# Kernel tuning notes

Hardware: AMD Instinct MI355X
Metric: run time of the kernel (lower is better)

## Reference

```python
"""Four post-norm (DeepNorm) layers of a chunk-causal hybrid streaming encoder trunk.

Each layer: x -> LN(alpha*x + W_o[ sig(g_a)*up_a(HGRN2(x)) + sig(g_b)*up_b(S5(x)) ])
            x -> LN(alpha*x + PEER(x))
Input  x: (BATCH, SEQ, D_MODEL) float32.
Output  : (BATCH, SEQ, D_MODEL).
"""
import math
import jax, jax.numpy as jnp
from jax import lax
import numpy as np

D_MODEL = 2048
BATCH = 1
SEQ = 8192
DEPTH = 4

CHUNK = 64
A_HEADS = 8
A_KDIM = 128
A_VDIM = 128
A_KWIDTH = A_HEADS * A_KDIM
A_VWIDTH = A_HEADS * A_VDIM
B_GROUPS = 64
B_GROUP_CH = 16
B_STATE = 64
B_WIDTH = B_GROUPS * B_GROUP_CH
S5_DT_MIN = 1e-3
S5_DT_MAX = 1e-1
S5_EIG_CLIP = -1e-4
IN_SIZES = (A_KWIDTH, A_KWIDTH, A_VWIDTH, A_VWIDTH, B_WIDTH, D_MODEL, D_MODEL)
IN_COLS = sum(IN_SIZES)
IN_SPLITS = tuple(int(v) for v in np.cumsum(IN_SIZES)[:-1])
P_HEADS = 8
P_QDIM = 256
P_HALF = P_QDIM // 2
P_NKEYS = 128
P_NEXP = P_NKEYS * P_NKEYS
P_TOPK = 16
P_BLOCK = 128
ALPHA = (2.0 * DEPTH) ** 0.25
BETA = (8.0 * DEPTH) ** -0.25
LN_EPS = 1e-5
RMS_EPS = 1e-6


def layer_norm(x, g, b):
    xf = x.astype(jnp.float32)
    mu = jnp.mean(xf, axis=-1, keepdims=True)
    var = jnp.mean(jnp.square(xf - mu), axis=-1, keepdims=True)
    y = (xf - mu) * lax.rsqrt(var + LN_EPS) * g.astype(jnp.float32) + b.astype(jnp.float32)
    return y.astype(x.dtype)


def hgrn2_lower_bounds(lb_logits):
    p = jax.nn.softmax(lb_logits.astype(jnp.float32), axis=0)
    c = jnp.cumsum(p, axis=0)
    return c - c[0:1]


def hgrn2_mixer(q, fz, i, g, lb, norm_g):
    bsz, L, _ = q.shape
    nc = L // CHUNK
    f32 = jnp.float32
    q = q.astype(f32); fz = fz.astype(f32); i = i.astype(f32)
    logf = jnp.logaddexp(jnp.log(lb), jnp.log1p(-lb) + jax.nn.log_sigmoid(fz))
    k = -jnp.expm1(logf)

    def to_chunks(t, d):
        return jnp.moveaxis(t.reshape(bsz, nc, CHUNK, A_HEADS, d), 1, 0)

    qc = to_chunks(q, A_KDIM)
    kc = to_chunks(k, A_KDIM)
    vc = to_chunks(i, A_VDIM)
    bc = jnp.cumsum(to_chunks(logf, A_KDIM), axis=2)
    mask = jnp.tril(jnp.ones((CHUNK, CHUNK), dtype=bool))[None, :, :, None, None]

    def step(S, inp):
        qq, kk, vv, bb = inp
        b_last = bb[:, -1]
        o_inter = jnp.einsum('bthd,bhdv->bthv', qq * jnp.exp(bb), S)
        diff = bb[:, :, None] - bb[:, None, :]
        decay = jnp.exp(jnp.where(mask, diff, -jnp.inf))
        att = jnp.sum(qq[:, :, None] * kk[:, None, :] * decay, axis=-1)
        o_intra = jnp.einsum('btsh,bshv->bthv', att, vv)
        k_tail = kk * jnp.exp(b_last[:, None] - bb)
        S = jnp.exp(b_last)[..., None] * S + jnp.einsum('bshd,bshv->bhdv', k_tail, vv)
        return S, o_inter + o_intra

    S0 = jnp.zeros((bsz, A_HEADS, A_KDIM, A_VDIM), f32)
    _, o = lax.scan(step, S0, (qc, kc, vc, bc))
    o = jnp.moveaxis(o, 0, 1).reshape(bsz, L, A_HEADS, A_VDIM)
    o = o * lax.rsqrt(jnp.mean(jnp.square(o), axis=-1, keepdims=True) + RMS_EPS)
    o = o * norm_g.astype(f32).reshape(A_HEADS, A_VDIM)
    o = o.reshape(bsz, L, A_VWIDTH) * jax.nn.sigmoid(g.astype(f32))
    return o


def _complex_affine_combine(e1, e2):
    a1r, a1i, b1r, b1i = e1
    a2r, a2i, b2r, b2i = e2
    ar = a2r * a1r - a2i * a1i
    ai = a2r * a1i + a2i * a1r
    br = a2r * b1r - a2i * b1i + b2r
    bi = a2r * b1i + a2i * b1r + b2i
    return ar, ai, br, bi


def s5_mixer(u, lam_re, lam_im, log_step, b_re, b_im, c_re, c_im, d, w_glu):
    bsz, L, _ = u.shape
    f32 = jnp.float32
    uf = u.astype(f32).reshape(bsz, L, B_GROUPS, B_GROUP_CH)
    lr = jnp.minimum(lam_re.astype(f32), S5_EIG_CLIP)
    li = lam_im.astype(f32)
    dt = jnp.exp(log_step.astype(f32))[:, None]
    mag = jnp.exp(lr * dt)
    ar = mag * jnp.cos(li * dt)
    ai = mag * jnp.sin(li * dt)
    den = lr * lr + li * li
    nr = ar - 1.0
    zr = (nr * lr + ai * li) / den
    zi = (ai * lr - nr * li) / den
    br_, bi_ = b_re.astype(f32), b_im.astype(f32)
    bbr = zr[..., None] * br_ - zi[..., None] * bi_
    bbi = zr[..., None] * bi_ + zi[..., None] * br_
    bur = jnp.einsum('blgn,gpn->blgp', uf, bbr)
    bui = jnp.einsum('blgn,gpn->blgp', uf, bbi)
    a_r = jnp.broadcast_to(ar, bur.shape)
    a_i = jnp.broadcast_to(ai, bui.shape)
    _, _, xr, xi = lax.associative_scan(_complex_affine_combine, (a_r, a_i, bur, bui), axis=1)
    y = (jnp.einsum('blgp,gnp->blgn', xr, c_re.astype(f32))
         - jnp.einsum('blgp,gnp->blgn', xi, c_im.astype(f32))
         + d.astype(f32) * uf)
    y = jax.nn.gelu(y).reshape(bsz, L, B_WIDTH)
    h = y @ w_glu.astype(f32)
    return h[..., :B_WIDTH] * jax.nn.sigmoid(h[..., B_WIDTH:])


def peer_ffn(x, w_q, keys, u_tab, v_tab):
    bsz, L, _ = x.shape
    f32 = jnp.float32
    q = (x @ w_q).astype(f32).reshape(bsz, L, P_HEADS, P_QDIM)
    kf = keys.astype(f32)
    s1 = jnp.einsum('blhd,hnd->blhn', q[..., :P_HALF], kf[:, 0])
    s2 = jnp.einsum('blhd,hnd->blhn', q[..., P_HALF:], kf[:, 1])
    v1, i1 = lax.top_k(s1, P_TOPK)
    v2, i2 = lax.top_k(s2, P_TOPK)
    cand = (v1[..., :, None] + v2[..., None, :]).reshape(bsz, L, P_HEADS, P_TOPK * P_TOPK)
    cid = (i1[..., :, None] * P_NKEYS + i2[..., None, :]).reshape(bsz, L, P_HEADS, P_TOPK * P_TOPK)
    vals, pos = lax.top_k(cand, P_TOPK)
    eid = jnp.take_along_axis(cid, pos, axis=-1)
    gate = jax.nn.softmax(vals, axis=-1).astype(x.dtype)
    nb = L // P_BLOCK

    def blocks(t):
        return jnp.moveaxis(t.reshape((bsz, nb, P_BLOCK) + t.shape[2:]), 1, 0)

    def block_fn(args):
        xb, eb, gb = args
        ue = jnp.take(u_tab, eb, axis=0)
        ve = jnp.take(v_tab, eb, axis=0)
        act = jax.nn.gelu(jnp.einsum('btd,bthkd->bthk', xb, ue)) * gb
        return jnp.einsum('bthk,bthkd->btd', act, ve).astype(x.dtype)

    y = lax.map(block_fn, (blocks(x), blocks(eid), blocks(gate)))
    return jnp.moveaxis(y, 0, 1).reshape(bsz, L, D_MODEL)


def setup_inputs(seed: int = 0) -> dict:
    key = jax.random.key(seed)
    ks = jax.random.split(key, 24)
    f32 = jnp.float32
    nrm = lambda k, s, sc: jax.random.normal(k, s, f32) * sc
    n_idx = jnp.arange(B_STATE, dtype=f32) * math.pi
    return {
        'x': nrm(ks[0], (BATCH, SEQ, D_MODEL), 1.0),
        'w_in': nrm(ks[1], (DEPTH, D_MODEL, IN_COLS), D_MODEL ** -0.5),
        'hgrn_lb_logits': nrm(ks[2], (DEPTH, A_KWIDTH), 0.1),
        'hgrn_norm_g': 1.0 + nrm(ks[3], (DEPTH, A_VWIDTH), 0.02),
        's5_lambda_re': -0.5 + nrm(ks[4], (DEPTH, B_GROUPS, B_STATE), 0.01),
        's5_lambda_im': n_idx + nrm(ks[5], (DEPTH, B_GROUPS, B_STATE), 0.01),
        's5_log_step': jax.random.uniform(ks[6], (DEPTH, B_GROUPS), f32, math.log(S5_DT_MIN), math.log(S5_DT_MAX)),
        's5_b_re': nrm(ks[7], (DEPTH, B_GROUPS, B_STATE, B_GROUP_CH), (2.0 * B_GROUP_CH) ** -0.5),
        's5_b_im': nrm(ks[8], (DEPTH, B_GROUPS, B_STATE, B_GROUP_CH), (2.0 * B_GROUP_CH) ** -0.5),
        's5_c_re': nrm(ks[9], (DEPTH, B_GROUPS, B_GROUP_CH, B_STATE), (2.0 * B_STATE) ** -0.5),
        's5_c_im': nrm(ks[10], (DEPTH, B_GROUPS, B_GROUP_CH, B_STATE), (2.0 * B_STATE) ** -0.5),
        's5_d': nrm(ks[11], (DEPTH, B_GROUPS, B_GROUP_CH), 1.0),
        's5_w_glu': nrm(ks[12], (DEPTH, B_WIDTH, 2 * B_WIDTH), B_WIDTH ** -0.5),
        'w_up_a': nrm(ks[13], (DEPTH, A_VWIDTH, D_MODEL), BETA * A_VWIDTH ** -0.5),
        'w_up_b': nrm(ks[14], (DEPTH, B_WIDTH, D_MODEL), BETA * B_WIDTH ** -0.5),
        'w_o': nrm(ks[15], (DEPTH, D_MODEL, D_MODEL), BETA * D_MODEL ** -0.5),
        'ln1_g': 1.0 + nrm(ks[16], (DEPTH, D_MODEL), 0.02),
        'ln1_b': nrm(ks[17], (DEPTH, D_MODEL), 0.02),
        'peer_w_q': nrm(ks[18], (DEPTH, D_MODEL, P_HEADS * P_QDIM), D_MODEL ** -0.5),
        'peer_keys': nrm(ks[19], (DEPTH, P_HEADS, 2, P_NKEYS, P_HALF), P_HALF ** -0.5),
        'peer_u': nrm(ks[20], (DEPTH, P_NEXP, D_MODEL), D_MODEL ** -0.5),
        'peer_v': nrm(ks[21], (DEPTH, P_NEXP, D_MODEL), BETA * D_MODEL ** -0.5),
        'ln2_g': 1.0 + nrm(ks[22], (DEPTH, D_MODEL), 0.02),
        'ln2_b': nrm(ks[23], (DEPTH, D_MODEL), 0.02),
    }


def reference(x, w_in, hgrn_lb_logits, hgrn_norm_g, s5_lambda_re, s5_lambda_im, s5_log_step,
              s5_b_re, s5_b_im, s5_c_re, s5_c_im, s5_d, s5_w_glu, w_up_a, w_up_b, w_o,
              ln1_g, ln1_b, peer_w_q, peer_keys, peer_u, peer_v, ln2_g, ln2_b):
    lbs = hgrn2_lower_bounds(hgrn_lb_logits)
    for l in range(DEPTH):
        proj = x @ w_in[l]
        qa, fa, ia, ga, ub, gate_a, gate_b = jnp.split(proj, IN_SPLITS, axis=-1)
        oa = hgrn2_mixer(qa, fa, ia, ga, lbs[l], hgrn_norm_g[l]).astype(x.dtype)
        ob = s5_mixer(ub, s5_lambda_re[l], s5_lambda_im[l], s5_log_step[l], s5_b_re[l], s5_b_im[l],
                      s5_c_re[l], s5_c_im[l], s5_d[l], s5_w_glu[l]).astype(x.dtype)
        merged = (jax.nn.sigmoid(gate_a) * (oa @ w_up_a[l])
                  + jax.nn.sigmoid(gate_b) * (ob @ w_up_b[l]))
        x = layer_norm(ALPHA * x + merged @ w_o[l], ln1_g[l], ln1_b[l])
        y = peer_ffn(x, peer_w_q[l], peer_keys[l], peer_u[l], peer_v[l])
        x = layer_norm(ALPHA * x + y, ln2_g[l], ln2_b[l])
    return x
```

## Files before the change

### kernel.hip

```cpp
#include <hip/hip_runtime.h>
#include <cstdio>
#include <cstdint>

#define LAS __attribute__((address_space(3)))
#define GAS __attribute__((address_space(1)))
typedef unsigned short bf16;
typedef unsigned v4u __attribute__((ext_vector_type(4)));
typedef unsigned v2u __attribute__((ext_vector_type(2)));
typedef float f32x4 __attribute__((ext_vector_type(4)));
typedef float f32x2 __attribute__((ext_vector_type(2)));
typedef short bf16x8 __attribute__((ext_vector_type(8)));
typedef short s16x4 __attribute__((ext_vector_type(4)));

#ifndef ONE_LAUNCH
#define ONE_LAUNCH 1
#endif

constexpr int T = 8192, D = 2048, DEPTH = 4, NIN = 9216;
constexpr int AW = 1024;
constexpr int NCH = 128;
constexpr float ALPHA = 1.6817928305074290f;
constexpr float LN_EPS = 1e-5f, RMS_EPS = 1e-6f;
constexpr int NEXP = 16384;
constexpr int LP = 160;
// ... 15 lines not shown
constexpr size_t WS_PM   = WS_KMAT + 9 * MiB;
constexpr size_t WS_E    = WS_PM + 64 * MiB;
constexpr size_t WS_X32  = WS_E + 64 * MiB;
constexpr size_t WS_X1   = WS_X32 + 64 * MiB;
constexpr size_t WS_XB   = WS_X1 + 64 * MiB;
constexpr size_t WS_Q    = WS_XB + 32 * MiB;
constexpr size_t WS_KK   = WS_Q + 16 * MiB;
constexpr size_t WS_V    = WS_KK + 16 * MiB;
constexpr size_t WS_SG   = WS_V + 16 * MiB;
constexpr size_t WS_UB   = WS_SG + 16 * MiB;
constexpr size_t WS_LOGF = WS_UB + 16 * MiB;
constexpr size_t WS_GR   = WS_LOGF + 32 * MiB;
constexpr size_t WS_GB   = WS_GR + 32 * MiB;
constexpr size_t WS_U    = WS_GB + 32 * MiB;
constexpr size_t WS_SP   = WS_U + 64 * MiB;
constexpr size_t WS_BL   = WS_SP + 32 * MiB;
constexpr size_t WS_XLOC = WS_BL + 1 * MiB;
constexpr size_t WS_XS   = WS_XLOC + 4 * MiB;
constexpr size_t WS_OAB  = WS_XS + 4 * MiB;
constexpr size_t WS_YB   = WS_OAB + 32 * MiB;
constexpr size_t WS_MG   = WS_YB + 16 * MiB;
constexpr size_t WS_R    = WS_MG + 32 * MiB;
constexpr size_t WS_SC   = WS_R + 64 * MiB;
constexpr size_t WS_TBU  = WS_SC + 64 * MiB;
constexpr size_t WS_TBV  = WS_TBU + 256 * MiB;
constexpr size_t WS_SEID = WS_TBV + 256 * MiB;
constexpr size_t WS_SGATE= WS_SEID + 6 * MiB;
constexpr size_t WS_PACK = WS_SGATE + 4 * MiB;
constexpr size_t WS_START= WS_PACK + 6 * MiB;
constexpr size_t WS_PACK2= WS_START + 1 * MiB;
constexpr size_t WS_XBS  = WS_PACK2 + 13 * MiB;
constexpr size_t WS_END  = WS_XBS + 32 * MiB;
constexpr size_t WS_XH = WS_XBS;
constexpr size_t WS_RH = WS_R;

constexpr int CW_TMO = 0, CW_CODE = 1;
constexpr int CW_BAR = 4096;

constexpr int RING_BYTES = 131072;
constexpr int LDSCTL_OFF = RING_BYTES, MISC_OFF = LDSCTL_OFF + 320;
constexpr int LDS_BYTES = 147456;

#define LDS_WAIT() asm volatile("s_waitcnt lgkmcnt(0)" ::: "memory")
#define VM_WAIT() asm volatile("s_waitcnt vmcnt(0)" ::: "memory")
__device__ __forceinline__ unsigned cvt_pk_bf16(float lo, float hi) { unsigned r; asm volatile("v_cvt_pk_bf16_f32 %0, %1, %2" : "=v"(r) : "v"(lo), "v"(hi)); return r; }
typedef _Float16 h2_t __attribute__((ext_vector_type(2)));
__device__ __forceinline__ unsigned cvt_pk_f16a(float lo, float hi) { unsigned r; asm volatile("v_cvt_pk_f16_f32 %0, %1, %2" : "=v"(r) : "v"(lo), "v"(hi)); return r; }
__device__ __forceinline__ unsigned cvt_pk_f16(float lo, float hi) { h2_t p; p.x = (_Float16)lo; p.y = (_Float16)hi; return __builtin_bit_cast(unsigned, p); }
__device__ __forceinline__ float dot2h(unsigned a, unsigned b, float c) { return __builtin_amdgcn_fdot2(__builtin_bit_cast(h2_t, a), __builtin_bit_cast(h2_t, b), c, false); }
__device__ __forceinline__ unsigned pkfmah(unsigned a, unsigned b, unsigned c) { return __builtin_bit_cast(unsigned, __builtin_elementwise_fma(__builtin_bit_cast(h2_t, a), __builtin_bit_cast(h2_t, b), __builtin_bit_cast(h2_t, c))); }
__device__ __forceinline__ float bf_lo(unsigned u) { return __uint_as_float(u << 16); }
__device__ __forceinline__ float bf_hi(unsigned u) { return __uint_as_float(u & 0xffff0000u); }
__device__ __forceinline__ float bf2f(bf16 b) { return __uint_as_float(((unsigned)b) << 16); }
__device__ __forceinline__ bf16 f2bf(float f) { return (bf16)(cvt_pk_bf16(f, 0.f) & 0xffffu); }
__device__ __forceinline__ float fexp(float x) { return __builtin_amdgcn_exp2f(x * 1.4426950408889634f); }
__device__ __forceinline__ float flog(float x) { return __builtin_amdgcn_logf(x) * 0.6931471805599453f; }
__device__ __forceinline__ float frcp(float x) { return __builtin_amdgcn_rcpf(x); }
__device__ __forceinline__ float gelu_tanh(float x) {
    const float u = 1.5957691216057308f * (x + 0.044715f * x * x * x);
    const float uc = fminf(fmaxf(u, -60.f), 60.f);
    return x * frcp(1.f + fexp(-uc));
}
__device__ __forceinline__ int lane_id() { int r; asm volatile("v_mbcnt_lo_u32_b32 %0, -1, 0\n\tv_mbcnt_hi_u32_b32 %0, -1, %0" : "=v"(r)); return r; }
__device__ __forceinline__ float wave_sum(float v) {
#pragma unroll
    for (int o = 1; o < 64; o <<= 1) v += __shfl_xor(v, o);
// ... 448 lines not shown
        { const int kb = r / 64, nb = r % 64;
            p0_transpose_item(GP(const float, a->in[I_WO]) + (size_t)l * 2048 * 2048, 2048, (bf16*)(ws + WS_WO) + (size_t)l * 2048 * 2048, 2048, 0, nb * 32, scr, kb * 64, nb * 32, F.lane); }
    }
    const size_t gt = (size_t)F.vcu * 512 + F.tid, NT = (size_t)F.G * 512;
    { const float* src = GP(const float, a->in[I_PWQ]); bf16* dst = (bf16*)(ws + WS_WQB);
      for (size_t i = gt; i < (size_t)DEPTH * D * D / 8; i += NT) { const f32x4 v0 = *(const f32x4*)(src + i * 8), v1 = *(const f32x4*)(src + i * 8 + 4);
          v4u w; w.x = cvt_pk_bf16(v0[0], v0[1]); w.y = cvt_pk_bf16(v0[2], v0[3]); w.z = cvt_pk_bf16(v1[0], v1[1]); w.w = cvt_pk_bf16(v1[2], v1[3]); *(v4u*)(dst + i * 8) = w; } }
    { const float* src = GP(const float, a->in[I_X]); bf16* dst = (bf16*)(ws + WS_XH);
      for (size_t i = gt; i < (size_t)T * D / 8; i += NT) { const int j = (int)(i & 3), row = (int)((i >> 2) & (T - 1)), sl = (int)(i >> 15);
          const float* sp = src + (size_t)row * D + sl * 32 + j * 8; const f32x4 v0 = *(const f32x4*)sp, v1 = *(const f32x4*)(sp + 4);
          v4u w; w.x = cvt_pk_f16(v0[0], v0[1]); w.y = cvt_pk_f16(v0[2], v0[3]); w.z = cvt_pk_f16(v1[0], v1[1]); w.w = cvt_pk_f16(v1[2], v1[3]); *(v4u*)(dst + i * 8) = w; } }
    { const float* keys = GP(const float, a->in[I_PKEYS]); bf16* dst = (bf16*)(ws + WS_BK);
      for (size_t i = gt; i < (size_t)DEPTH * 8 * 256 * 256 / 8; i += NT) { const int jj = (int)(i & 31) * 8; const int row = (int)((i >> 5) & 255); const size_t lh = i >> 13; const int half = row >> 7, n = row & 127;
          v4u w = (v4u){0u, 0u, 0u, 0u};
          if ((jj >> 7) == half) { const float* s = keys + ((lh * 2 + half) * 128 + n) * 128 + (jj & 127); const f32x4 v0 = *(const f32x4*)s, v1 = *(const f32x4*)(s + 4);
              w.x = cvt_pk_bf16(v0[0], v0[1]); w.y = cvt_pk_bf16(v0[2], v0[3]); w.z = cvt_pk_bf16(v1[0], v1[1]); w.w = cvt_pk_bf16(v1[2], v1[3]); }
          *(v4u*)(dst + i * 8) = w; } }
    if (gt < 1024) { const float* lg = GP(const float, a->in[I_LBL]); float* lbo = (float*)(ws + WS_LB); const int d = (int)gt;
        const float z0 = lg[d], z1 = lg[1024 + d], z2 = lg[2048 + d], z3 = lg[3072 + d]; const float mx = fmaxf(fmaxf(z0, z1), fmaxf(z2, z3));
        const float e0 = expf(z0 - mx), e1 = expf(z1 - mx), e2 = expf(z2 - mx), e3 = expf(z3 - mx); const float inv = 1.f / (e0 + e1 + e2 + e3);
        lbo[d] = 0.f; lbo[1024 + d] = e1 * inv; lbo[2048 + d] = (e1 + e2) * inv; lbo[3072 + d] = (e1 + e2 + e3) * inv; }
    for (size_t i = gt; i < (size_t)DEPTH * 64 * 64; i += NT) {
        const size_t lg_ = i >> 6;
        const double lr = fmin((double)GP(const float, a->in[I_LRE])[i], -1e-4), li = (double)GP(const float, a->in[I_LIM])[i], dt = exp_d((double)GP(const float, a->in[I_LSTEP])[lg_]);
        const double mag = exp_d(lr * dt); double sn, cs; sincos_d(li * dt, sn, cs);
        const double ar = mag * cs, ai = mag * sn, den = lr * lr + li * li, nr = ar - 1.0;
        const double zr = (nr * lr + ai * li) / den, zi = (ai * lr - nr * li) / den;
        const float* br = GP(const float, a->in[I_BRE]) + i * 16; const float* bi = GP(const float, a->in[I_BIM]) + i * 16; float* bb = (float*)(ws + WS_BB) + i * 32;
#pragma unroll
        for (int m = 0; m < 16; ++m) { const double b_r = br[m], b_i = bi[m]; bb[2 * m] = (float)(zr * b_r - zi * b_i); bb[2 * m + 1] = (float)(zr * b_i + zi * b_r); }
        float* ap = (float*)(ws + WS_APOW) + (lg_ * 65 * 64 + (i & 63)) * 2; double pr = 1.0, pi = 0.0;
        for (int dl = 0; dl < 65; ++dl) { ap[dl * 128] = (float)pr; ap[dl * 128 + 1] = (float)pi; const double t = pr * ar - pi * ai; pi = pr * ai + pi * ar; pr = t; }
    }
    for (int it = gw; it < 2 * DEPTH * 1024; it += NGW) {
        const int tb = it >> 12, l = (it >> 10) & 3, eb = it & 1023;
        const int pe = eb * 16 + (F.lane >> 2), i1 = (pe & 1023) >> 3, i2 = (pe & 7) * 16 + (((pe >> 10) - i1) & 15);
        const float* src = GP(const float, a->in[tb ? I_PV : I_PU]) + ((size_t)l * NEXP + i1 * 128 + i2) * D + (F.lane & 3) * 8;
        bf16* dst = (bf16*)(ws + (tb ? WS_TBV : WS_TBU)) + (size_t)l * 64 * NEXP * 32 + ((size_t)(eb * 16 + (F.lane >> 2)) * 4 + ((F.lane & 3) ^ ((F.lane >> 4) & 3))) * 8;
#pragma unroll 8
        for (int ks = 0; ks < 64; ++ks) { const f32x4 v0 = __builtin_nontemporal_load((const f32x4*)(src + ks * 32)), v1 = __builtin_nontemporal_load((const f32x4*)(src + ks * 32 + 4));
            v4u w; w.x = cvt_pk_f16(v0[0], v0[1]); w.y = cvt_pk_f16(v0[2], v0[3]); w.z = cvt_pk_f16(v1[0], v1[1]); w.w = cvt_pk_f16(v1[2], v1[3]);
            *(v4u*)(dst + (size_t)ks * NEXP * 32) = w; }
    }
}
__device__ __forceinline__ double dummy_unused_(double x) { return x; }

__device__ __forceinline__ void phase_prologue_b(const Frame& F0) {
    Frame F = F0; F.tid = F.wave * 64 + lane_id(); asm volatile("" : "+v"(F.tid)); F.lane = F.tid & 63;
    unsigned char* ws = opqg(F.ws); const __attribute__((address_space(4))) Args* a = opq(F.ka);
    const float* APOW = (const float*)(ws + WS_APOW); const float* BB = (const float*)(ws + WS_BB);
    LAS float* AP = (LAS float*)(F.lds); LAS float* BL = (LAS float*)(F.lds + 33280); LAS float* CR = (LAS float*)(F.lds + 41472); LAS float* CI = (LAS float*)(F.lds + 45568); LAS float* SDL = (LAS float*)(F.lds + 49664);
    bf16* KM = (bf16*)(ws + WS_KMAT); bf16* PM = (bf16*)(ws + WS_PM); bf16* E = (bf16*)(ws + WS_E);
    for (int lg = F.vcu; lg < DEPTH * 64; lg += F.G) {
        for (int i = F.tid; i < 65 * 64 * 2 / 4; i += 512) ((LAS f32x4*)AP)[i] = ((const f32x4*)(APOW + (size_t)lg * 65 * 128))[i];
        ((LAS f32x4*)BL)[F.tid] = ((const f32x4*)(BB + (size_t)lg * 2048))[F.tid];
        if (F.tid < 256) ((LAS f32x4*)CR)[F.tid] = ((const f32x4*)(GP(const float, a->in[I_CRE]) + (size_t)lg * 1024))[F.tid];
        else ((LAS f32x4*)CI)[F.tid - 256] = ((const f32x4*)(GP(const float, a->in[I_CIM]) + (size_t)lg * 1024))[F.tid - 256];
        if (F.tid < 16) SDL[F.tid] = GP(const float, a->in[I_SD])[lg * 16 + F.tid];
        __syncthreads();
        for (int task = F.tid; task < 65 * 16; task += 512) {
            const int n = task & 15, idx = task >> 4;
            float sm[16];
#pragma unroll
            for (int m = 0; m < 16; ++m) sm[m] = 0.f;
            if (idx > 0) { const int dl = idx - 1;
#pragma unroll 4
                for (int p = 0; p < 64; ++p) { const f32x2 av = *(const LAS f32x2*)(AP + (dl * 64 + p) * 2); const float c_r = CR[n * 64 + p], c_i = CI[n * 64 + p];
                    const float car = c_r * av[0] - c_i * av[1], cai = c_r * av[1] + c_i * av[0];
#pragma unroll
                    for (int q = 0; q < 8; ++q) { const f32x4 b4 = *(const LAS f32x4*)(BL + p * 32 + q * 4); sm[2 * q] += car * b4[0] - cai * b4[1]; sm[2 * q + 1] += car * b4[2] - cai * b4[3]; } }
                if (dl == 0) { const float dv = SDL[n];
#pragma unroll
                    for (int m = 0; m < 16; ++m) sm[m] += (m == n) ? dv : 0.f; } }
            v4u w0, w1; w0.x = cvt_pk_bf16(sm[0], sm[1]); w0.y = cvt_pk_bf16(sm[2], sm[3]); w0.z = cvt_pk_bf16(sm[4], sm[5]); w0.w = cvt_pk_bf16(sm[6], sm[7]);
            w1.x = cvt_pk_bf16(sm[8], sm[9]); w1.y = cvt_pk_bf16(sm[10], sm[11]); w1.z = cvt_pk_bf16(sm[12], sm[13]); w1.w = cvt_pk_bf16(sm[14], sm[15]);
// ... 289 lines not shown
            acc += acc1;
            v2u w; w.x = cvt_pk_bf16(gelu_tanh(acc[0]), gelu_tanh(acc[1])); w.y = cvt_pk_bf16(gelu_tanh(acc[2]), gelu_tanh(acc[3]));
            *(v2u*)(YB + ((size_t)(jb * 16 + fr) * 64 + tau) * AW + g * 16 + fq * 4) = w;
        }
        __syncthreads();
    }
}

__device__ __forceinline__ void phase_ln(const Frame& F0, int l, int which) {
    Frame F = F0; F.tid = F.wave * 64 + lane_id(); asm volatile("" : "+v"(F.tid)); F.lane = F.tid & 63;
    unsigned char* ws = opqg(F.ws); const __attribute__((address_space(4))) Args* a = opq(F.ka);
    const bf16* RS = (const bf16*)(ws + WS_RH); bf16* XS = (bf16*)(ws + WS_XH);
    const bool last = (which == 1 && l == DEPTH - 1); float* OUT = GP(float, a->out);
    const float* gam = GP(const float, a->in[which == 0 ? I_LN1G : I_LN2G]) + (size_t)l * D; const float* bet = GP(const float, a->in[which == 0 ? I_LN1B : I_LN2B]) + (size_t)l * D;
    const int gw = F.vcu * 8 + F.wave, NGW = F.G * 8;
    const int j = F.lane & 3, rr = (F.lane >> 2) & 1, sl = F.lane >> 3;
    for (int rp = gw; rp < T / 2; rp += NGW) {
        const int row = 2 * rp + rr;
        const size_t eo = ((size_t)sl * T + row) * 32 + j * 8;
        v4u w[8];
#pragma unroll
        for (int i = 0; i < 8; ++i) w[i] = *(const v4u*)(RS + eo + (size_t)i * 8 * T * 32);
        float v[64]; float s = 0.f;
#pragma unroll
        for (int i = 0; i < 8; ++i) { const unsigned ww[4] = {w[i].x, w[i].y, w[i].z, w[i].w};
#pragma unroll
            for (int k = 0; k < 4; ++k) { const h2_t hv = __builtin_bit_cast(h2_t, ww[k]); v[8 * i + 2 * k] = (float)hv.x; v[8 * i + 2 * k + 1] = (float)hv.y; s += (float)hv.x + (float)hv.y; } }
        s += __shfl_xor(s, 1); s += __shfl_xor(s, 2); s += __shfl_xor(s, 8); s += __shfl_xor(s, 16); s += __shfl_xor(s, 32);
        const float mean = s * (1.f / D); float s2 = 0.f;
#pragma unroll
        for (int i = 0; i < 64; ++i) { v[i] -= mean; s2 += v[i] * v[i]; }
        s2 += __shfl_xor(s2, 1); s2 += __shfl_xor(s2, 2); s2 += __shfl_xor(s2, 8); s2 += __shfl_xor(s2, 16); s2 += __shfl_xor(s2, 32);
        const float rstd = __builtin_amdgcn_rsqf(s2 * (1.f / D) + LN_EPS);
#pragma unroll
        for (int i = 0; i < 8; ++i) { const int e0 = (8 * i + sl) * 32 + j * 8;
            const f32x4 g0 = *(const f32x4*)(gam + e0), g1 = *(const f32x4*)(gam + e0 + 4), b0 = *(const f32x4*)(bet + e0), b1 = *(const f32x4*)(bet + e0 + 4);
            const f32x4 y0 = (f32x4){v[8 * i], v[8 * i + 1], v[8 * i + 2], v[8 * i + 3]} * rstd * g0 + b0, y1 = (f32x4){v[8 * i + 4], v[8 * i + 5], v[8 * i + 6], v[8 * i + 7]} * rstd * g1 + b1;
            if (last) { *(f32x4*)(OUT + (size_t)row * D + e0) = y0; *(f32x4*)(OUT + (size_t)row * D + e0 + 4) = y1; }
            else { v4u o; o.x = cvt_pk_f16(y0[0], y0[1]); o.y = cvt_pk_f16(y0[2], y0[3]); o.z = cvt_pk_f16(y1[0], y1[1]); o.w = cvt_pk_f16(y1[2], y1[3]); *(v4u*)(XS + eo + (size_t)i * 8 * T * 32) = o; } }
    }
}

constexpr int PK_TV = 0, PK_EID = 65536, PK_GATE = 81920;
__device__ __forceinline__ int f2key(float x) { const int b = __float_as_int(x); return b ^ ((b >> 31) & 0x7fffffff); }
__device__ __forceinline__ float key2f(int k) { return __int_as_float(k ^ ((k >> 31) & 0x7fffffff)); }
__device__ __forceinline__ int imed3(int a, int b, int c) { int r; asm("v_med3_i32 %0, %1, %2, %3" : "=v"(r) : "v"(a), "v"(b), "v"(c)); return r; }
#define INSK(kx) do { const int _x = (kx); _Pragma("unroll") for (int _k = 15; _k > 0; --_k) tk[_k] = imed3(tk[_k - 1], tk[_k], _x); tk[0] = max(tk[0], _x); } while (0)
__device__ __forceinline__ void phase_topk(const Frame& F0, int l) {
    Frame F = F0; F.tid = F.wave * 64 + lane_id(); asm volatile("" : "+v"(F.tid)); F.lane = F.tid & 63;
    unsigned char* ws = opqg(F.ws);
    const float* SC = (const float*)(ws + WS_SC); int* SEID = (int*)(ws + WS_SEID); float* SGATE = (float*)(ws + WS_SGATE); unsigned char* START = ws + WS_START;
    LAS int* TK = (LAS int*)(F.lds + PK_TV); LAS int* EIDL = (LAS int*)(F.lds + PK_EID); LAS float* GATEL = (LAS float*)(F.lds + PK_GATE);
    for (int tb = F.vcu; tb < T / 32; tb += F.G) {
        const int t0 = tb * 32;
        { const int tok = F.tid >> 4, hh = F.tid & 15;
          const v4u* sp = (const v4u*)((const bf16*)SC + (size_t)(t0 + tok) * 2048 + hh * 128);
          int tk[16];
#pragma unroll
          for (int k = 0; k < 16; ++k) tk[k] = (int)0x80000000;
#pragma unroll 2
          for (int i = 0; i < 16; ++i) { const v4u s0 = sp[i]; const unsigned sw[4] = {s0.x, s0.y, s0.z, s0.w};
#pragma unroll
              for (int x = 0; x < 4; ++x) { INSK((f2key(bf_lo(sw[x])) & ~127) | (127 - (8 * i + 2 * x))); INSK((f2key(bf_hi(sw[x])) & ~127) | (127 - (8 * i + 2 * x + 1))); } }
#pragma unroll
          for (int k = 0; k < 16; ++k) TK[F.tid * 16 + k] = tk[k]; }
        __syncthreads();
        if ((F.tid & 1) == 0) {
            float v1[16], v2[16];
#pragma unroll
            for (int k = 0; k < 16; ++k) { v1[k] = key2f(TK[F.tid * 16 + k] & ~127); v2[k] = key2f(TK[(F.tid + 1) * 16 + k] & ~127); }
            int tk[16];
#pragma unroll
// ... 25 lines not shown
                        const bool up0 = (F.lane & k) == 0, up1 = ((64 + F.lane) & k) == 0;
                        k0 = (up0 == lower) ? min(k0, o0) : max(k0, o0); k1 = (up1 == lower) ? min(k1, o1) : max(k1, o1); }
                }
            const size_t t = (size_t)(t0 + tok);
            { const int r0 = k0 >> 17, r1 = k1 >> 17; int mine = 0;
#pragma unroll
              for (int r = 1; r < 16; ++r) { const int c = __builtin_popcountll(__ballot(r0 < r)) + __builtin_popcountll(__ballot(r1 < r)); mine = (F.lane == r) ? c : mine; }
              if (F.lane < 16) START[t * 16 + F.lane] = (unsigned char)mine; }
            SEID[t * LP + F.lane] = k0 >> 7; SEID[t * LP + 64 + F.lane] = k1 >> 7;
            SGATE[t * 128 + F.lane] = GATEL[tok * 128 + (k0 & 127)]; SGATE[t * 128 + 64 + F.lane] = GATEL[tok * 128 + (k1 & 127)];
        }
        __syncthreads();
    }
}
typedef __bf16 bf2_t __attribute__((ext_vector_type(2)));
__device__ __forceinline__ float dot2bf(unsigned a, unsigned b, float c) { return __builtin_amdgcn_fdot2_f32_bf16(__builtin_bit_cast(bf2_t, a), __builtin_bit_cast(bf2_t, b), c, false); }
__device__ __forceinline__ void peer_stage(const Frame& F, const bf16* gsrc, int bo) {
#pragma unroll
    for (int i = 0; i < 8; ++i) { const int p = i * 8 + F.wave;
        __builtin_amdgcn_global_load_lds((const unsigned*)((const char*)gsrc + p * 1024 + F.lane * 16), (LAS unsigned*)(F.lds + bo + p * 1024), 16, 0, 0); }
}
__device__ __forceinline__ void peer_dma(const Frame& F, const void* gsrc, int bo) {
    const unsigned ldsbase = (unsigned)(size_t)(F.lds + bo) + (unsigned)F.wave * 1024u;
#pragma unroll
    for (int i = 0; i < 8; ++i) { const char* g = (const char*)gsrc + (i * 8 + F.wave) * 1024 + F.lane * 16; const unsigned m = ldsbase + i * 8192u;
        asm volatile("s_mov_b32 m0, %0\n\ts_nop 0\n\tglobal_load_lds_dwordx4 %1, off" :: "s"(m), "v"((GAS const char*)g) : "memory"); }
}
__device__ __forceinline__ int wave_max_i(int v) {
#pragma unroll
    for (int o = 1; o < 64; o <<= 1) v = max(v, __shfl_xor(v, o));
    return __builtin_amdgcn_readfirstlane(v);
}
template <int K> __device__ __forceinline__ unsigned dppq(unsigned v) { return (unsigned)__builtin_amdgcn_mov_dpp((int)v, K * 0x55, 0xf, 0xf, true); }
__device__ __forceinline__ float quad_sum(float v) {
    v += __int_as_float(__builtin_amdgcn_mov_dpp(__float_as_int(v), 0xB1, 0xf, 0xf, true));
    v += __int_as_float(__builtin_amdgcn_mov_dpp(__float_as_int(v), 0x4E, 0xf, 0xf, true));
    return v;
}
constexpr int UCAP0 = 24, UCAP1 = 12, UCAP2 = 12, UCAP3 = 8;
__device__ __forceinline__ void phase_peer_u(const Frame& F0, int l) {
    Frame F = F0; F.tid = F.wave * 64 + lane_id(); asm volatile("" : "+v"(F.tid)); F.lane = F.tid & 63;
    unsigned char* ws = opqg(F.ws);
    const bf16* TU = (const bf16*)(ws + WS_TBU) + (size_t)l * 64 * NEXP * 32;
    const int* SEID = (const int*)(ws + WS_SEID); const float* SGATE = (const float*)(ws + WS_SGATE); unsigned* PACK = (unsigned*)(ws + WS_PACK); unsigned char* START = ws + WS_START;
    const bf16* XBS = (const bf16*)(ws + WS_XBS); unsigned* PACK2 = (unsigned*)(ws + WS_PACK2);
    const int qd = F.lane >> 2, jc = F.lane & 3;
    for (int unit = F.vcu; unit < 256; unit += F.G) {
        const int tt = unit & 15, er = unit >> 4; const size_t t = (size_t)tt * 512 + F.tid;
        const int lo = START[t * 16 + er], hi = (er < 15) ? (int)START[t * 16 + er + 1] : 128;
        const int cnt = hi - lo;
        int key = (cnt << 6) | (63 - F.lane);
#pragma unroll
        for (int k = 2; k <= 64; k <<= 1)
#pragma unroll
            for (int j = k >> 1; j > 0; j >>= 1) { const int o = __shfl_xor(key, j); const bool lower = (F.lane & j) == 0, up = (F.lane & k) == 0;
                key = (up == lower) ? max(key, o) : min(key, o); }
        int tl[4], glo[4], gcnt[4], gmax[4];
#pragma unroll
        for (int a = 0; a < 4; ++a) { const int kk = __shfl(key, a * 16 + qd); tl[a] = 63 - (kk & 63); gcnt[a] = kk >> 6; glo[a] = __shfl(lo, tl[a]);
            gmax[a] = __builtin_amdgcn_readfirstlane(__shfl(key, a * 16)) >> 6; }
        const size_t tbase = (size_t)tt * 512 + F.wave * 64;
        unsigned ro0[UCAP0 / 4], ro1[UCAP1 / 4], ro2[UCAP2 / 4], ro3[UCAP3 / 4];
#define LOADRO(arr, a, CAP) _Pragma("unroll") for (int i = 0; i < CAP / 4; ++i) { const int s = 4 * i + jc; const int e = SEID[(tbase + tl[a]) * LP + glo[a] + s]; \
            const int row = (s < gcnt[a]) ? (e & 1023) : 0; arr[i] = (unsigned)((row << 6) + (((row >> 2) & 3) << 4)); }
        LOADRO(ro0, 0, UCAP0) LOADRO(ro1, 1, UCAP1) LOADRO(ro2, 2, UCAP2) LOADRO(ro3, 3, UCAP3)
#undef LOADRO
        float ac0[UCAP0], ac1[UCAP1], ac2[UCAP2], ac3[UCAP3];
#pragma unroll
        for (int s = 0; s < UCAP0; ++s) ac0[s] = 0.f;
#pragma unroll
        for (int s = 0; s < UCAP1; ++s) ac1[s] = 0.f;
#pragma unroll
        for (int s = 0; s < UCAP2; ++s) ac2[s] = 0.f;
#pragma unroll
        for (int s = 0; s < UCAP3; ++s) ac3[s] = 0.f;
        const bf16* gsl0 = TU + (size_t)er * 1024 * 32;
#define XA(a) ((const v4u*)(XBS + (tbase + tl[a]) * 32) + jc)
        v4u xs[4];
#pragma unroll
        for (int a = 0; a < 4; ++a) xs[a] = XA(a)[0];
        peer_dma(F, gsl0, 0);
        VM_WAIT(); __syncthreads();
#pragma unroll 1
        for (int ks = 0; ks < 64; ++ks) {
            const int bo = (ks & 1) * 65536, jx = jc << 4;
            v4u xn[4];
            const int kn = (ks + 1 < 64) ? ks + 1 : ks;
#pragma unroll
            for (int a = 0; a < 4; ++a) xn[a] = XA(a)[(size_t)kn * T * 4];
            if (ks + 1 < 64) peer_dma(F, gsl0 + (size_t)kn * NEXP * 32, bo ^ 65536);
#define URD(B, arr, g) { asm volatile("" : "+v"(arr[g])); B[0] = *(const LAS v4u*)(F.lds + bo + (dppq<0>(arr[g]) ^ jx)); B[1] = *(const LAS v4u*)(F.lds + bo + (dppq<1>(arr[g]) ^ jx)); \
                B[2] = *(const LAS v4u*)(F.lds + bo + (dppq<2>(arr[g]) ^ jx)); B[3] = *(const LAS v4u*)(F.lds + bo + (dppq<3>(arr[g]) ^ jx)); }
#define UCP(B, acc, a, g) { _Pragma("unroll") for (int q = 0; q < 4; ++q) { float p0 = acc[4 * (g) + q]; \
                p0 = dot2h(B[q].x, xs[a].x, p0); p0 = dot2h(B[q].y, xs[a].y, p0); p0 = dot2h(B[q].z, xs[a].z, p0); p0 = dot2h(B[q].w, xs[a].w, p0); acc[4 * (g) + q] = p0; } }
            { v4u BE[4], BO[4];
              URD(BE, ro0, 0) __builtin_amdgcn_sched_barrier(0);
              URD(BO, ro0, 1) UCP(BE, ac0, 0, 0)
              __builtin_amdgcn_sched_barrier(0);
              URD(BE, ro0, 2) UCP(BO, ac0, 0, 1)
              __builtin_amdgcn_sched_barrier(0);
              URD(BO, ro0, 3) UCP(BE, ac0, 0, 2)
              __builtin_amdgcn_sched_barrier(0);
              URD(BE, ro0, 4) UCP(BO, ac0, 0, 3)
              __builtin_amdgcn_sched_barrier(0);
              URD(BO, ro0, 5) UCP(BE, ac0, 0, 4)
              __builtin_amdgcn_sched_barrier(0);
              URD(BE, ro1, 0) UCP(BO, ac0, 0, 5)
              __builtin_amdgcn_sched_barrier(0);
              URD(BO, ro1, 1) UCP(BE, ac1, 1, 0)
              __builtin_amdgcn_sched_barrier(0);
              URD(BE, ro1, 2) UCP(BO, ac1, 1, 1)
              __builtin_amdgcn_sched_barrier(0);
              URD(BO, ro2, 0) UCP(BE, ac1, 1, 2)
              __builtin_amdgcn_sched_barrier(0);
              URD(BE, ro2, 1) UCP(BO, ac2, 2, 0)
              __builtin_amdgcn_sched_barrier(0);
              URD(BO, ro2, 2) UCP(BE, ac2, 2, 1)
              __builtin_amdgcn_sched_barrier(0);
              URD(BE, ro3, 0) UCP(BO, ac2, 2, 2)
              __builtin_amdgcn_sched_barrier(0);
              URD(BO, ro3, 1) UCP(BE, ac3, 3, 0)
              __builtin_amdgcn_sched_barrier(0);
              UCP(BO, ac3, 3, 1) }
#undef URD
#undef UCP
#pragma unroll
            for (int a = 0; a < 4; ++a) xs[a] = xn[a];
            VM_WAIT(); __syncthreads();
        }
        float gt0[UCAP0 / 4], gt1[UCAP1 / 4], gt2[UCAP2 / 4], gt3[UCAP3 / 4];
#define UGT(gt, a, CAP) { const float* gp_ = SGATE + (tbase + tl[a]) * 128; _Pragma("unroll") for (int i = 0; i < CAP / 4; ++i) gt[i] = gp_[min(glo[a] + 4 * i + jc, 127)]; }
        UGT(gt0, 0, UCAP0) UGT(gt1, 1, UCAP1) UGT(gt2, 2, UCAP2) UGT(gt3, 3, UCAP3)
#undef UGT
#define UOUT(arr, acc, gt, a, CAP) { const size_t tk = tbase + tl[a]; _Pragma("unroll") for (int s = 0; s < CAP; ++s) { const float tot = quad_sum(acc[s]); \
            if ((s & 3) == jc && s < NSLOT) { unsigned wv = 0u; if (s < gcnt[a]) { const float av = gelu_tanh(tot) * gt[s >> 2]; wv = (arr[s >> 2] << 16) | (cvt_pk_f16(av, 0.f) & 0xffffu); } \
                PACK2[(tk * 16 + er) * NSLOT + s] = wv; } } \
            _Pragma("unroll") for (int s = CAP; s < NSLOT; ++s) if ((s & 3) == jc && s >= gcnt[a]) PACK2[(tk * 16 + er) * NSLOT + s] = 0u; }
        UOUT(ro0, ac0, gt0, 0, UCAP0) UOUT(ro1, ac1, gt1, 1, UCAP1) UOUT(ro2, ac2, gt2, 2, UCAP2) UOUT(ro3, ac3, gt3, 3, UCAP3)
#undef UOUT
#undef XA
        { int myrank = 0; const int mykey = (cnt << 6) | (63 - F.lane);
          for (int p = 0; p < 64; ++p) myrank += (__shfl(key, p) > mykey) ? 1 : 0;
          const int cap = myrank < 16 ? UCAP0 : (myrank < 32 ? UCAP1 : (myrank < 48 ? UCAP2 : UCAP3));
          const v4u* xsp = (const v4u*)(XBS + t * 32);
          for (int s = cap; s < cnt; ++s) {
              const int pos = lo + s, e = SEID[t * LP + pos]; const int f = (e >> 2) & 3; float d = 0.f;
              for (int ks = 0; ks < 64; ++ks)
#pragma unroll
                  for (int j = 0; j < 4; ++j) { const v4u u4 = *(const v4u*)(TU + (((size_t)ks * NEXP + e) * 4 + (j ^ f)) * 8); const v4u x4 = xsp[(size_t)ks * T * 4 + j];
                      d = dot2h(u4.x, x4.x, d); d = dot2h(u4.y, x4.y, d); d = dot2h(u4.z, x4.z, d); d = dot2h(u4.w, x4.w, d); }
              const int row = e & 1023;
              const unsigned wv = ((unsigned)((row << 6) + (((row >> 2) & 3) << 4)) << 16) | (cvt_pk_f16(gelu_tanh(d) * SGATE[t * 128 + pos], 0.f) & 0xffffu);
              if (s < NSLOT) PACK2[(t * 16 + er) * NSLOT + s] = wv; else PACK[t * LP + pos] = wv; }
        }
    }
}
#ifndef VBLK
#define VBLK 2
#endif
#if VBLK == 4
#define VTT(x, j) (4 * ((x) & 3) + ((j) & 3))
#define VDS(x, j, it) (32 * ((x) >> 2) + 8 * (it) + ((j) >> 2))
#elif VBLK == 8
#define VTT(x, j) (8 * ((x) & 1) + ((j) & 7))
#define VDS(x, j, it) (16 * ((x) >> 1) + 4 * (it) + ((j) >> 3))
#elif VBLK == 2
#define VTT(x, j) (2 * (x) + ((j) & 1))
#define VDS(x, j, it) (16 * (it) + ((j) >> 1))
#else
#define VTT(x, j) ((j) & 15)
#define VDS(x, j, it) (((x) * 32 + (j) + 256 * (it)) >> 4)
#endif
__device__ __forceinline__ void phase_peer_v(const Frame& F0, int l) {
    Frame F = F0; F.tid = F.wave * 64 + lane_id(); asm volatile("" : "+v"(F.tid)); F.lane = F.tid & 63;
    unsigned char* ws = opqg(F.ws);
    const bf16* TV = (const bf16*)(ws + WS_TBV) + (size_t)l * 64 * NEXP * 32; const bf16* XS = (const bf16*)(ws + WS_XH); bf16* RS = (bf16*)(ws + WS_RH);
    const unsigned* PACK = (const unsigned*)(ws + WS_PACK); const unsigned char* START = ws + WS_START; const unsigned* PACK2 = (const unsigned*)(ws + WS_PACK2);
    for (int it = 0; it * F.G + F.vcu < 1024; ++it) {
        int tt, ds;
        if (F.G == 256) { const int x = F.vcu >> 5, j = F.vcu & 31; tt = VTT(x, j); ds = VDS(x, j, it); }
        else { const int unit = it * F.G + F.vcu; tt = unit & 15; ds = unit >> 4; }
        const size_t t = (size_t)tt * 512 + F.tid;
        const v4u st4 = *(const v4u*)(START + t * 16);
// ... 194 lines not shown
```

Before: 5.609 ms.

## Quantize PEER up-projection weights and activations to int8 with sdot4

Converts the PEER expert up-projection (U) table from fp16 to per-expert-scaled int8 in the prologue, and quantizes the post-LN1 activations to per-row int8 inside the layer norm. The peer_u gather-dot loops then use integer sdot4 accumulation over half as many K steps, rescaling by the row and expert scales before GELU. This halves bytes streamed per expert row and doubles math throughput per instruction. In exchange it adds quantization error to the expert activations, which may exceed the tolerance.

```diff
diff --git a/kernel.hip b/kernel.hip
--- a/kernel.hip
+++ b/kernel.hip
@@ -71,6 +71,9 @@
 constexpr size_t WS_XBS  = WS_PACK2 + 13 * MiB;
 constexpr size_t WS_END  = WS_XBS + 32 * MiB;
 constexpr size_t WS_XH = WS_XBS;
+constexpr size_t WS_XQ = WS_X1;
+constexpr size_t WS_SX = WS_X1 + 16 * MiB;
+constexpr size_t WS_SU = WS_X1 + 17 * MiB;
 constexpr size_t WS_RH = WS_R;
 
 constexpr int CW_TMO = 0, CW_CODE = 1;
@@ -585,15 +588,33 @@
         float* ap = (float*)(ws + WS_APOW) + (lg_ * 65 * 64 + (i & 63)) * 2; double pr = 1.0, pi = 0.0;
         for (int dl = 0; dl < 65; ++dl) { ap[dl * 128] = (float)pr; ap[dl * 128 + 1] = (float)pi; const double t = pr * ar - pi * ai; pi = pr * ai + pi * ar; pr = t; }
     }
-    for (int it = gw; it < 2 * DEPTH * 1024; it += NGW) {
-        const int tb = it >> 12, l = (it >> 10) & 3, eb = it & 1023;
+    for (int it = gw; it < DEPTH * 1024; it += NGW) {
+        const int l = it >> 10, eb = it & 1023;
         const int pe = eb * 16 + (F.lane >> 2), i1 = (pe & 1023) >> 3, i2 = (pe & 7) * 16 + (((pe >> 10) - i1) & 15);
-        const float* src = GP(const float, a->in[tb ? I_PV : I_PU]) + ((size_t)l * NEXP + i1 * 128 + i2) * D + (F.lane & 3) * 8;
-        bf16* dst = (bf16*)(ws + (tb ? WS_TBV : WS_TBU)) + (size_t)l * 64 * NEXP * 32 + ((size_t)(eb * 16 + (F.lane >> 2)) * 4 + ((F.lane & 3) ^ ((F.lane >> 4) & 3))) * 8;
+        const float* src = GP(const float, a->in[I_PV]) + ((size_t)l * NEXP + i1 * 128 + i2) * D + (F.lane & 3) * 8;
+        bf16* dst = (bf16*)(ws + WS_TBV) + (size_t)l * 64 * NEXP * 32 + ((size_t)(eb * 16 + (F.lane >> 2)) * 4 + ((F.lane & 3) ^ ((F.lane >> 4) & 3))) * 8;
 #pragma unroll 8
         for (int ks = 0; ks < 64; ++ks) { const f32x4 v0 = __builtin_nontemporal_load((const f32x4*)(src + ks * 32)), v1 = __builtin_nontemporal_load((const f32x4*)(src + ks * 32 + 4));
             v4u w; w.x = cvt_pk_f16(v0[0], v0[1]); w.y = cvt_pk_f16(v0[2], v0[3]); w.z = cvt_pk_f16(v1[0], v1[1]); w.w = cvt_pk_f16(v1[2], v1[3]);
             *(v4u*)(dst + (size_t)ks * NEXP * 32) = w; }
+    }
+    for (int it = gw; it < DEPTH * 4096; it += NGW) {
+        const int l = it >> 12, q4 = it & 4095, c = F.lane & 15;
+        const int pe = q4 * 4 + (F.lane >> 4), i1 = (pe & 1023) >> 3, i2 = (pe & 7) * 16 + (((pe >> 10) - i1) & 15);
+        const float* src = GP(const float, a->in[I_PU]) + ((size_t)l * NEXP + i1 * 128 + i2) * D + c * 4;
+        unsigned hv[64]; float m = 0.f;
+#pragma unroll
+        for (int i = 0; i < 32; ++i) { const f32x4 v = __builtin_nontemporal_load((const f32x4*)(src + i * 64));
+            m = fmaxf(fmaxf(m, fmaxf(fabsf(v[0]), fabsf(v[1]))), fmaxf(fabsf(v[2]), fabsf(v[3])));
+            hv[2 * i] = cvt_pk_f16(v[0], v[1]); hv[2 * i + 1] = cvt_pk_f16(v[2], v[3]); }
+        m = fmaxf(m, __shfl_xor(m, 1)); m = fmaxf(m, __shfl_xor(m, 2)); m = fmaxf(m, __shfl_xor(m, 4)); m = fmaxf(m, __shfl_xor(m, 8));
+        const float sc = (m > 0.f) ? m * (1.f / 127.f) : 1.f, inv = (m > 0.f) ? 127.f / m : 0.f;
+        if (c == 0) ((float*)(ws + WS_SU))[(size_t)l * NEXP + pe] = sc;
+        unsigned char* dst = ws + WS_TBU + (size_t)l * 32 * NEXP * 64 + (size_t)pe * 64 + (((c >> 2) ^ ((pe >> 2) & 3)) * 16 + (c & 3) * 4);
+#pragma unroll
+        for (int i = 0; i < 32; ++i) { const h2_t p0 = __builtin_bit_cast(h2_t, hv[2 * i]), p1 = __builtin_bit_cast(h2_t, hv[2 * i + 1]);
+            const int q0 = (int)__builtin_rintf((float)p0.x * inv), q1 = (int)__builtin_rintf((float)p0.y * inv), q2 = (int)__builtin_rintf((float)p1.x * inv), q3 = (int)__builtin_rintf((float)p1.y * inv);
+            *(unsigned*)(dst + (size_t)i * NEXP * 64) = (unsigned)(q0 & 255) | ((unsigned)(q1 & 255) << 8) | ((unsigned)(q2 & 255) << 16) | ((unsigned)q3 << 24); }
     }
 }
 __device__ __forceinline__ double dummy_unused_(double x) { return x; }
@@ -949,12 +970,28 @@
         for (int i = 0; i < 64; ++i) { v[i] -= mean; s2 += v[i] * v[i]; }
         s2 += __shfl_xor(s2, 1); s2 += __shfl_xor(s2, 2); s2 += __shfl_xor(s2, 8); s2 += __shfl_xor(s2, 16); s2 += __shfl_xor(s2, 32);
         const float rstd = __builtin_amdgcn_rsqf(s2 * (1.f / D) + LN_EPS);
+        float amax = 0.f;
 #pragma unroll
         for (int i = 0; i < 8; ++i) { const int e0 = (8 * i + sl) * 32 + j * 8;
             const f32x4 g0 = *(const f32x4*)(gam + e0), g1 = *(const f32x4*)(gam + e0 + 4), b0 = *(const f32x4*)(bet + e0), b1 = *(const f32x4*)(bet + e0 + 4);
             const f32x4 y0 = (f32x4){v[8 * i], v[8 * i + 1], v[8 * i + 2], v[8 * i + 3]} * rstd * g0 + b0, y1 = (f32x4){v[8 * i + 4], v[8 * i + 5], v[8 * i + 6], v[8 * i + 7]} * rstd * g1 + b1;
             if (last) { *(f32x4*)(OUT + (size_t)row * D + e0) = y0; *(f32x4*)(OUT + (size_t)row * D + e0 + 4) = y1; }
-            else { v4u o; o.x = cvt_pk_f16(y0[0], y0[1]); o.y = cvt_pk_f16(y0[2], y0[3]); o.z = cvt_pk_f16(y1[0], y1[1]); o.w = cvt_pk_f16(y1[2], y1[3]); *(v4u*)(XS + eo + (size_t)i * 8 * T * 32) = o; } }
+            else { v4u o; o.x = cvt_pk_f16(y0[0], y0[1]); o.y = cvt_pk_f16(y0[2], y0[3]); o.z = cvt_pk_f16(y1[0], y1[1]); o.w = cvt_pk_f16(y1[2], y1[3]); *(v4u*)(XS + eo + (size_t)i * 8 * T * 32) = o; }
+            if (which == 0) {
+#pragma unroll
+                for (int k = 0; k < 4; ++k) { v[8 * i + k] = y0[k]; v[8 * i + 4 + k] = y1[k]; amax = fmaxf(amax, fmaxf(fabsf(y0[k]), fabsf(y1[k]))); } } }
+        if (which == 0) {
+            amax = fmaxf(amax, __shfl_xor(amax, 1)); amax = fmaxf(amax, __shfl_xor(amax, 2)); amax = fmaxf(amax, __shfl_xor(amax, 8)); amax = fmaxf(amax, __shfl_xor(amax, 16)); amax = fmaxf(amax, __shfl_xor(amax, 32));
+            const float inv = (amax > 0.f) ? 127.f / amax : 0.f;
+            if (j == 0 && sl == 0) ((float*)(ws + WS_SX))[row] = (amax > 0.f) ? amax * (1.f / 127.f) : 1.f;
+            unsigned char* xq = ws + WS_XQ + (size_t)row * 64 + (sl & 1) * 32 + j * 8;
+#pragma unroll
+            for (int i = 0; i < 8; ++i) { int q[8];
+#pragma unroll
+                for (int k = 0; k < 8; ++k) q[k] = (int)__builtin_rintf(v[8 * i + k] * inv);
+                v2u o; o.x = (unsigned)(q[0] & 255) | ((unsigned)(q[1] & 255) << 8) | ((unsigned)(q[2] & 255) << 16) | ((unsigned)q[3] << 24);
+                o.y = (unsigned)(q[4] & 255) | ((unsigned)(q[5] & 255) << 8) | ((unsigned)(q[6] & 255) << 16) | ((unsigned)q[7] << 24);
+                *(v2u*)(xq + (size_t)(4 * i + (sl >> 1)) * T * 64) = o; } }
     }
 }
 
@@ -1046,6 +1083,12 @@
     return __builtin_amdgcn_readfirstlane(v);
 }
 template <int K> __device__ __forceinline__ unsigned dppq(unsigned v) { return (unsigned)__builtin_amdgcn_mov_dpp((int)v, K * 0x55, 0xf, 0xf, true); }
+__device__ __forceinline__ int sdot4(unsigned a, unsigned b, int c) { return __builtin_amdgcn_sdot4((int)a, (int)b, c, false); }
+__device__ __forceinline__ int quad_sum_i(int v) {
+    v += __builtin_amdgcn_mov_dpp(v, 0xB1, 0xf, 0xf, true);
+    v += __builtin_amdgcn_mov_dpp(v, 0x4E, 0xf, 0xf, true);
+    return v;
+}
 __device__ __forceinline__ float quad_sum(float v) {
     v += __int_as_float(__builtin_amdgcn_mov_dpp(__float_as_int(v), 0xB1, 0xf, 0xf, true));
     v += __int_as_float(__builtin_amdgcn_mov_dpp(__float_as_int(v), 0x4E, 0xf, 0xf, true));
@@ -1055,9 +1098,10 @@
 __device__ __forceinline__ void phase_peer_u(const Frame& F0, int l) {
     Frame F = F0; F.tid = F.wave * 64 + lane_id(); asm volatile("" : "+v"(F.tid)); F.lane = F.tid & 63;
     unsigned char* ws = opqg(F.ws);
-    const bf16* TU = (const bf16*)(ws + WS_TBU) + (size_t)l * 64 * NEXP * 32;
+    const bf16* TU = (const bf16*)(ws + WS_TBU) + (size_t)l * 32 * NEXP * 32;
     const int* SEID = (const int*)(ws + WS_SEID); const float* SGATE = (const float*)(ws + WS_SGATE); unsigned* PACK = (unsigned*)(ws + WS_PACK); unsigned char* START = ws + WS_START;
-    const bf16* XBS = (const bf16*)(ws + WS_XBS); unsigned* PACK2 = (unsigned*)(ws + WS_PACK2);
+    const bf16* XBS = (const bf16*)(ws + WS_XQ); unsigned* PACK2 = (unsigned*)(ws + WS_PACK2);
+    const float* SX = (const float*)(ws + WS_SX); const float* SU = (const float*)(ws + WS_SU) + (size_t)l * NEXP;
     const int qd = F.lane >> 2, jc = F.lane & 3;
     for (int unit = F.vcu; unit < 256; unit += F.G) {
         const int tt = unit & 15, er = unit >> 4; const size_t t = (size_t)tt * 512 + F.tid;
@@ -1079,15 +1123,15 @@
             const int row = (s < gcnt[a]) ? (e & 1023) : 0; arr[i] = (unsigned)((row << 6) + (((row >> 2) & 3) << 4)); }
         LOADRO(ro0, 0, UCAP0) LOADRO(ro1, 1, UCAP1) LOADRO(ro2, 2, UCAP2) LOADRO(ro3, 3, UCAP3)
 #undef LOADRO
-        float ac0[UCAP0], ac1[UCAP1], ac2[UCAP2], ac3[UCAP3];
-#pragma unroll
-        for (int s = 0; s < UCAP0; ++s) ac0[s] = 0.f;
-#pragma unroll
-        for (int s = 0; s < UCAP1; ++s) ac1[s] = 0.f;
-#pragma unroll
-        for (int s = 0; s < UCAP2; ++s) ac2[s] = 0.f;
-#pragma unroll
-        for (int s = 0; s < UCAP3; ++s) ac3[s] = 0.f;
+        int ac0[UCAP0], ac1[UCAP1], ac2[UCAP2], ac3[UCAP3];
+#pragma unroll
+        for (int s = 0; s < UCAP0; ++s) ac0[s] = 0;
+#pragma unroll
+        for (int s = 0; s < UCAP1; ++s) ac1[s] = 0;
+#pragma unroll
+        for (int s = 0; s < UCAP2; ++s) ac2[s] = 0;
+#pragma unroll
+        for (int s = 0; s < UCAP3; ++s) ac3[s] = 0;
         const bf16* gsl0 = TU + (size_t)er * 1024 * 32;
 #define XA(a) ((const v4u*)(XBS + (tbase + tl[a]) * 32) + jc)
         v4u xs[4];
@@ -1096,17 +1140,17 @@
         peer_dma(F, gsl0, 0);
         VM_WAIT(); __syncthreads();
 #pragma unroll 1
-        for (int ks = 0; ks < 64; ++ks) {
+        for (int ks = 0; ks < 32; ++ks) {
             const int bo = (ks & 1) * 65536, jx = jc << 4;
             v4u xn[4];
-            const int kn = (ks + 1 < 64) ? ks + 1 : ks;
+            const int kn = (ks + 1 < 32) ? ks + 1 : ks;
 #pragma unroll
             for (int a = 0; a < 4; ++a) xn[a] = XA(a)[(size_t)kn * T * 4];
-            if (ks + 1 < 64) peer_dma(F, gsl0 + (size_t)kn * NEXP * 32, bo ^ 65536);
+            if (ks + 1 < 32) peer_dma(F, gsl0 + (size_t)kn * NEXP * 32, bo ^ 65536);
 #define URD(B, arr, g) { asm volatile("" : "+v"(arr[g])); B[0] = *(const LAS v4u*)(F.lds + bo + (dppq<0>(arr[g]) ^ jx)); B[1] = *(const LAS v4u*)(F.lds + bo + (dppq<1>(arr[g]) ^ jx)); \
                 B[2] = *(const LAS v4u*)(F.lds + bo + (dppq<2>(arr[g]) ^ jx)); B[3] = *(const LAS v4u*)(F.lds + bo + (dppq<3>(arr[g]) ^ jx)); }
-#define UCP(B, acc, a, g) { _Pragma("unroll") for (int q = 0; q < 4; ++q) { float p0 = acc[4 * (g) + q]; \
-                p0 = dot2h(B[q].x, xs[a].x, p0); p0 = dot2h(B[q].y, xs[a].y, p0); p0 = dot2h(B[q].z, xs[a].z, p0); p0 = dot2h(B[q].w, xs[a].w, p0); acc[4 * (g) + q] = p0; } }
+#define UCP(B, acc, a, g) { _Pragma("unroll") for (int q = 0; q < 4; ++q) { int p0 = acc[4 * (g) + q]; \
+                p0 = sdot4(B[q].x, xs[a].x, p0); p0 = sdot4(B[q].y, xs[a].y, p0); p0 = sdot4(B[q].z, xs[a].z, p0); p0 = sdot4(B[q].w, xs[a].w, p0); acc[4 * (g) + q] = p0; } }
             { v4u BE[4], BO[4];
               URD(BE, ro0, 0) __builtin_amdgcn_sched_barrier(0);
               URD(BO, ro0, 1) UCP(BE, ac0, 0, 0)
@@ -1143,14 +1187,15 @@
             VM_WAIT(); __syncthreads();
         }
         float gt0[UCAP0 / 4], gt1[UCAP1 / 4], gt2[UCAP2 / 4], gt3[UCAP3 / 4];
-#define UGT(gt, a, CAP) { const float* gp_ = SGATE + (tbase + tl[a]) * 128; _Pragma("unroll") for (int i = 0; i < CAP / 4; ++i) gt[i] = gp_[min(glo[a] + 4 * i + jc, 127)]; }
-        UGT(gt0, 0, UCAP0) UGT(gt1, 1, UCAP1) UGT(gt2, 2, UCAP2) UGT(gt3, 3, UCAP3)
+        float sq0[UCAP0 / 4], sq1[UCAP1 / 4], sq2[UCAP2 / 4], sq3[UCAP3 / 4];
+#define UGT(gt, sq, arr, a, CAP) { const float* gp_ = SGATE + (tbase + tl[a]) * 128; const float sx_ = SX[tbase + tl[a]]; _Pragma("unroll") for (int i = 0; i < CAP / 4; ++i) { gt[i] = gp_[min(glo[a] + 4 * i + jc, 127)]; sq[i] = sx_ * SU[er * 1024 + (int)(arr[i] >> 6)]; } }
+        UGT(gt0, sq0, ro0, 0, UCAP0) UGT(gt1, sq1, ro1, 1, UCAP1) UGT(gt2, sq2, ro2, 2, UCAP2) UGT(gt3, sq3, ro3, 3, UCAP3)
 #undef UGT
-#define UOUT(arr, acc, gt, a, CAP) { const size_t tk = tbase + tl[a]; _Pragma("unroll") for (int s = 0; s < CAP; ++s) { const float tot = quad_sum(acc[s]); \
-            if ((s & 3) == jc && s < NSLOT) { unsigned wv = 0u; if (s < gcnt[a]) { const float av = gelu_tanh(tot) * gt[s >> 2]; wv = (arr[s >> 2] << 16) | (cvt_pk_f16(av, 0.f) & 0xffffu); } \
+#define UOUT(arr, acc, gt, sq, a, CAP) { const size_t tk = tbase + tl[a]; _Pragma("unroll") for (int s = 0; s < CAP; ++s) { const int toti = quad_sum_i(acc[s]); \
+            if ((s & 3) == jc && s < NSLOT) { unsigned wv = 0u; if (s < gcnt[a]) { const float av = gelu_tanh((float)toti * sq[s >> 2]) * gt[s >> 2]; wv = (arr[s >> 2] << 16) | (cvt_pk_f16(av, 0.f) & 0xffffu); } \
                 PACK2[(tk * 16 + er) * NSLOT + s] = wv; } } \
             _Pragma("unroll") for (int s = CAP; s < NSLOT; ++s) if ((s & 3) == jc && s >= gcnt[a]) PACK2[(tk * 16 + er) * NSLOT + s] = 0u; }
-        UOUT(ro0, ac0, gt0, 0, UCAP0) UOUT(ro1, ac1, gt1, 1, UCAP1) UOUT(ro2, ac2, gt2, 2, UCAP2) UOUT(ro3, ac3, gt3, 3, UCAP3)
+        UOUT(ro0, ac0, gt0, sq0, 0, UCAP0) UOUT(ro1, ac1, gt1, sq1, 1, UCAP1) UOUT(ro2, ac2, gt2, sq2, 2, UCAP2) UOUT(ro3, ac3, gt3, sq3, 3, UCAP3)
 #undef UOUT
 #undef XA
         { int myrank = 0; const int mykey = (cnt << 6) | (63 - F.lane);
@@ -1158,11 +1203,12 @@
           const int cap = myrank < 16 ? UCAP0 : (myrank < 32 ? UCAP1 : (myrank < 48 ? UCAP2 : UCAP3));
           const v4u* xsp = (const v4u*)(XBS + t * 32);
           for (int s = cap; s < cnt; ++s) {
-              const int pos = lo + s, e = SEID[t * LP + pos]; const int f = (e >> 2) & 3; float d = 0.f;
-              for (int ks = 0; ks < 64; ++ks)
+              const int pos = lo + s, e = SEID[t * LP + pos]; const int f = (e >> 2) & 3; int di = 0;
+              for (int ks = 0; ks < 32; ++ks)
 #pragma unroll
                   for (int j = 0; j < 4; ++j) { const v4u u4 = *(const v4u*)(TU + (((size_t)ks * NEXP + e) * 4 + (j ^ f)) * 8); const v4u x4 = xsp[(size_t)ks * T * 4 + j];
-                      d = dot2h(u4.x, x4.x, d); d = dot2h(u4.y, x4.y, d); d = dot2h(u4.z, x4.z, d); d = dot2h(u4.w, x4.w, d); }
+                      di = sdot4(u4.x, x4.x, di); di = sdot4(u4.y, x4.y, di); di = sdot4(u4.z, x4.z, di); di = sdot4(u4.w, x4.w, di); }
+              const float d = (float)di * SX[t] * SU[e];
               const int row = e & 1023;
               const unsigned wv = ((unsigned)((row << 6) + (((row >> 2) & 3) << 4)) << 16) | (cvt_pk_f16(gelu_tanh(d) * SGATE[t * 128 + pos], 0.f) & 0xffffu);
               if (s < NSLOT) PACK2[(t * 16 + er) * NSLOT + s] = wv; else PACK[t * LP + pos] = wv; }
```

Result: faster. 5.297 ms (-5.6%).
